# Kernel tuning notes

Hardware: AMD Instinct MI355X
Metric: run time of the kernel (lower is better)

Reference implementation:

```python
"""Hybrid decoder trunk: 2 layers with interleaved + parallel token mixers and a macaron SwiGLU channel mixer.

Layer l (pre-RMSNorm before every sub-layer, plain residual adds):
  h += 0.5 * SwiGLU_a(norm(h))
  even l: h += W_out [ dilated sliding-window attention heads (LongNet mixture of dilations)
                       || MoBA block-sparse attention heads ]  (one combined q/k/v projection)
  odd l : h += differential attention (Diff-Transformer) with one combined q/k/v projection
  h += 0.5 * SwiGLU_b(norm(h))
final RMSNorm.  All mixers are causal; rotary positions (theta 10000, full head dim) on q/k.

Inputs:  x (BATCH, SEQ, D_MODEL) float32 plus per-layer stacked weights.
Output:  (BATCH, SEQ, D_MODEL).
"""
import math
import jax, jax.numpy as jnp
from jax import lax

D_MODEL = 2048
BATCH = 2
SEQ = 8192
DEPTH = 2

HEAD_DIM = 128
N_HEADS_A = D_MODEL // (2 * HEAD_DIM)
N_HEADS_B = D_MODEL // (2 * HEAD_DIM)
WIDTH_A = N_HEADS_A * HEAD_DIM
WIDTH_B = N_HEADS_B * HEAD_DIM
DILATED_BRANCHES = ((128, 1), (512, 4), (2048, 16))
DIL_BLOCK = 128
MOBA_BLOCK = 256
MOBA_TOPK = 3
MOBA_Q_CHUNK = 64
N_HEADS_C = D_MODEL // (2 * HEAD_DIM)
D_FF = 256 * (-(-(8 * D_MODEL // 3) // 256))
ROPE_THETA = 10000.0
NORM_EPS = 1e-6
SUBLN_EPS = 1e-5
DENSE_Q_BLOCK = 128
NEG_INF = -1e30
N_EVEN = (DEPTH + 1) // 2
N_ODD = DEPTH // 2


def rmsnorm(x, g, eps=NORM_EPS):
    xf = x.astype(jnp.float32)
    y = xf * lax.rsqrt(jnp.mean(xf * xf, axis=-1, keepdims=True) + eps)
    return (y * g.astype(jnp.float32)).astype(x.dtype)


def rope(x):
    S, D = x.shape[-2], x.shape[-1]
    half = D // 2
    inv_freq = ROPE_THETA ** (-jnp.arange(half, dtype=jnp.float32) / half)
    ang = jnp.arange(S, dtype=jnp.float32)[:, None] * inv_freq[None, :]
    cos, sin = jnp.cos(ang), jnp.sin(ang)
    xf = x.astype(jnp.float32)
    x1, x2 = xf[..., :half], xf[..., half:]
    return jnp.concatenate([x1 * cos - x2 * sin, x2 * cos + x1 * sin], axis=-1).astype(x.dtype)


def swiglu(x, w_in, w_out):
    g, u = jnp.split(x @ w_in, 2, axis=-1)
    return (jax.nn.silu(g) * u) @ w_out


def dilated_branch(q, k, v, window, dilation):
    """Causal dilated window: query t attends t, t-d, t-2d, ... down to t-window.
    q,k,v (B,H,S,D). Returns normalised output (B,H,S,D) f32 and log-denominator (B,H,S) f32."""
    B, H, S, D = q.shape
    L = S // dilation
    reach = window // dilation
    Q = DIL_BLOCK
    nblk = -(-L // Q)
    Lp = nblk * Q

    def strided_blocks(t):
        t = t.reshape(B, H, L, dilation, D).transpose(0, 1, 3, 2, 4)
        t = jnp.pad(t, ((0, 0), (0, 0), (0, 0), (0, Lp - L), (0, 0)))
        return t.reshape(B, H, dilation, nblk, Q, D)

    def with_prev(t):
        prev = jnp.pad(t[:, :, :, :-1], ((0, 0), (0, 0), (0, 0), (1, 0), (0, 0), (0, 0)))
        return jnp.concatenate([prev, t], axis=4)

    qb = strided_blocks(q)
    kw = with_prev(strided_blocks(k))
    vw = with_prev(strided_blocks(v))
    qi = jnp.arange(Q)[:, None] + Q
    kj = jnp.arange(2 * Q)[None, :]
    dist = qi - kj
    blk = jnp.arange(nblk)[:, None, None]
    mask = (dist >= 0) & (dist <= reach) & (blk * Q + kj - Q >= 0)
    s = jnp.einsum('bhrnqd,bhrnkd->bhrnqk', qb, kw).astype(jnp.float32) * (D ** -0.5)
    s = jnp.where(mask, s, NEG_INF)
    m = jnp.max(s, axis=-1, keepdims=True)
    p = jnp.exp(s - m)
    den = jnp.sum(p, axis=-1, keepdims=True)
    o = jnp.einsum('bhrnqk,bhrnkd->bhrnqd', p / den, vw.astype(jnp.float32))
    lse = (m + jnp.log(den))[..., 0]
    o = o.reshape(B, H, dilation, Lp, D)[:, :, :, :L].transpose(0, 1, 3, 2, 4).reshape(B, H, S, D)
    lse = lse.reshape(B, H, dilation, Lp)[:, :, :, :L].transpose(0, 1, 3, 2).reshape(B, H, S)
    return o, lse


def dilated_mixture(q, k, v):
    outs, lses = zip(*[dilated_branch(q, k, v, w, d) for (w, d) in DILATED_BRANCHES])
    wts = jax.nn.softmax(jnp.stack(lses, axis=0), axis=0)
    return jnp.sum(wts[..., None] * jnp.stack(outs, axis=0), axis=0).astype(q.dtype)


def moba_attention(q, k, v):
    """MoBA: each query picks top-k fully-past 256-blocks by q . mean(k_block), plus its own block (causal).
    q,k,v (B,H,S,D) -> (B,H,S,D)."""
    B, H, S, D = q.shape
    T = MOBA_BLOCK
    nb = -(-S // T)
    Sp = nb * T
    pad = ((0, 0), (0, 0), (0, Sp - S), (0, 0))
    kp, vp = jnp.pad(k, pad), jnp.pad(v, pad)
    kb, vb = kp.reshape(B, H, nb, T, D), vp.reshape(B, H, nb, T, D)
    k_mean = jnp.mean(kb.astype(jnp.float32), axis=3)
    q_blk = jnp.arange(S) // T
    past = jnp.arange(nb)[None, :] < q_blk[:, None]
    gate = jnp.einsum('bhsd,bhnd->bhsn', q.astype(jnp.float32), k_mean)
    gate = jnp.where(past, gate, NEG_INF)
    top = min(MOBA_TOPK, nb)
    _, sel = lax.top_k(gate, top)
    sel_ok = sel < q_blk[:, None]
    C = MOBA_Q_CHUNK
    nq = S // C

    def chunks(t):
        return jnp.moveaxis(t.reshape(B, H, nq, C, *t.shape[3:]), 2, 0)

    bi = jnp.arange(B)[:, None, None, None]
    hi = jnp.arange(H)[None, :, None, None]
    scale = D ** -0.5

    def step(args):
        qc, sc, okc, c = args
        k_sel = kb[bi, hi, sc]
        v_sel = vb[bi, hi, sc]
        own = (c * C) // T
        k_own = lax.dynamic_slice_in_dim(kp, own * T, T, axis=2)
        v_own = lax.dynamic_slice_in_dim(vp, own * T, T, axis=2)
        s_sel = jnp.einsum('bhqd,bhqjtd->bhqjt', qc, k_sel).astype(jnp.float32) * scale
        s_sel = jnp.where(okc[..., None], s_sel, NEG_INF).reshape(B, H, C, top * T)
        qpos = c * C + jnp.arange(C)
        kpos = own * T + jnp.arange(T)
        s_own = jnp.einsum('bhqd,bhtd->bhqt', qc, k_own).astype(jnp.float32) * scale
        s_own = jnp.where(kpos[None, :] <= qpos[:, None], s_own, NEG_INF)
        p = jax.nn.softmax(jnp.concatenate([s_sel, s_own], axis=-1), axis=-1).astype(v.dtype)
        p_sel = p[..., :top * T].reshape(B, H, C, top, T)
        p_own = p[..., top * T:]
        return (jnp.einsum('bhqjt,bhqjtd->bhqd', p_sel, v_sel)
                + jnp.einsum('bhqt,bhtd->bhqd', p_own, v_own))

    o = lax.map(step, (chunks(q), chunks(sel), chunks(sel_ok), jnp.arange(nq)))
    return jnp.moveaxis(o, 0, 2).reshape(B, H, S, D)


def even_mixer(h, w_in, w_out):
    B, S, _ = h.shape
    qa, ka, va, qb, kb, vb = jnp.split(
        h @ w_in, [WIDTH_A, 2 * WIDTH_A, 3 * WIDTH_A, 3 * WIDTH_A + WIDTH_B, 3 * WIDTH_A + 2 * WIDTH_B], axis=-1)

    def heads(t, n):
        return t.reshape(B, S, n, HEAD_DIM).transpose(0, 2, 1, 3)

    o_a = dilated_mixture(rope(heads(qa, N_HEADS_A)), rope(heads(ka, N_HEADS_A)), heads(va, N_HEADS_A))
    o_b = moba_attention(rope(heads(qb, N_HEADS_B)), rope(heads(kb, N_HEADS_B)), heads(vb, N_HEADS_B))
    o = jnp.concatenate([o_a, o_b.astype(o_a.dtype)], axis=1)
    return o.transpose(0, 2, 1, 3).reshape(B, S, WIDTH_A + WIDTH_B) @ w_out


def diff_attention(q1, q2, k1, k2, v, lam):
    """Causal (softmax(q1 k1^T) - lam * softmax(q2 k2^T)) v, swept over 128-query blocks.
    q*,k* (B,H,S,d), v (B,H,S,2d) -> (B,H,S,2d)."""
    B, H, S, d = q1.shape
    Q = DENSE_Q_BLOCK
    nq = S // Q
    kpos = jnp.arange(S)
    scale = d ** -0.5

    def blocks(t):
        return jnp.moveaxis(t.reshape(B, H, nq, Q, d), 2, 0)

    def step(args):
        a, b, c = args
        qpos = c * Q + jnp.arange(Q)
        mask = kpos[None, :] <= qpos[:, None]
        s1 = jnp.where(mask, jnp.einsum('bhqd,bhkd->bhqk', a, k1).astype(jnp.float32) * scale, NEG_INF)
        s2 = jnp.where(mask, jnp.einsum('bhqd,bhkd->bhqk', b, k2).astype(jnp.float32) * scale, NEG_INF)
        w = jax.nn.softmax(s1, axis=-1) - lam * jax.nn.softmax(s2, axis=-1)
        return jnp.einsum('bhqk,bhke->bhqe', w.astype(v.dtype), v)

    o = lax.map(step, (blocks(q1), blocks(q2), jnp.arange(nq)))
    return jnp.moveaxis(o, 0, 2).reshape(B, H, S, 2 * d)


def diff_mixer(h, w_in, w_out, lq1, lk1, lq2, lk2, subln_g, lambda_init):
    B, S, _ = h.shape
    H, d = N_HEADS_C, HEAD_DIM
    q, k, v = jnp.split(h @ w_in, 3, axis=-1)
    q = rope(q.reshape(B, S, H, 2, d).transpose(0, 2, 3, 1, 4))
    k = rope(k.reshape(B, S, H, 2, d).transpose(0, 2, 3, 1, 4))
    v = v.reshape(B, S, H, 2 * d).transpose(0, 2, 1, 3)
    f32 = jnp.float32
    lam = (jnp.exp(jnp.sum(lq1.astype(f32) * lk1.astype(f32)))
           - jnp.exp(jnp.sum(lq2.astype(f32) * lk2.astype(f32))) + lambda_init)
    o = diff_attention(q[:, :, 0], q[:, :, 1], k[:, :, 0], k[:, :, 1], v, lam)
    o = rmsnorm(o, subln_g, SUBLN_EPS) * (1.0 - lambda_init)
    return o.transpose(0, 2, 1, 3).reshape(B, S, H * 2 * d) @ w_out


def lambda_init_fn(layer):
    return 0.8 - 0.6 * math.exp(-0.3 * layer)


def setup_inputs(seed: int = 0) -> dict:
    key = jax.random.key(seed)
    ks = iter(jax.random.split(key, 24))

    def nrm(shape, fan_in):
        return jax.random.normal(next(ks), shape, jnp.float32) * fan_in ** -0.5

    def gain(shape):
        return 1.0 + 0.02 * jax.random.normal(next(ks), shape, jnp.float32)

    def small(shape):
        return 0.1 * jax.random.normal(next(ks), shape, jnp.float32)

    w_even = 3 * (WIDTH_A + WIDTH_B)
    w_odd = 3 * N_HEADS_C * 2 * HEAD_DIM
    return {
        "x": jax.random.normal(next(ks), (BATCH, SEQ, D_MODEL), jnp.float32),
        "ffa_norm": gain((DEPTH, D_MODEL)),
        "ffa_w_in": nrm((DEPTH, D_MODEL, 2 * D_FF), D_MODEL),
        "ffa_w_out": nrm((DEPTH, D_FF, D_MODEL), D_FF),
        "mix_norm": gain((DEPTH, D_MODEL)),
        "even_w_in": nrm((N_EVEN, D_MODEL, w_even), D_MODEL),
        "even_w_out": nrm((N_EVEN, WIDTH_A + WIDTH_B, D_MODEL), WIDTH_A + WIDTH_B),
        "odd_w_in": nrm((N_ODD, D_MODEL, w_odd), D_MODEL),
        "odd_w_out": nrm((N_ODD, N_HEADS_C * 2 * HEAD_DIM, D_MODEL), N_HEADS_C * 2 * HEAD_DIM),
        "lambda_q1": small((N_ODD, HEAD_DIM)),
        "lambda_k1": small((N_ODD, HEAD_DIM)),
        "lambda_q2": small((N_ODD, HEAD_DIM)),
        "lambda_k2": small((N_ODD, HEAD_DIM)),
        "subln_norm": gain((N_ODD, 2 * HEAD_DIM)),
        "ffb_norm": gain((DEPTH, D_MODEL)),
        "ffb_w_in": nrm((DEPTH, D_MODEL, 2 * D_FF), D_MODEL),
        "ffb_w_out": nrm((DEPTH, D_FF, D_MODEL), D_FF),
        "final_norm": gain((D_MODEL,)),
    }


def reference(x, ffa_norm, ffa_w_in, ffa_w_out, mix_norm, even_w_in, even_w_out, odd_w_in, odd_w_out,
              lambda_q1, lambda_k1, lambda_q2, lambda_k2, subln_norm, ffb_norm, ffb_w_in, ffb_w_out,
              final_norm):
    h = x
    for l in range(DEPTH):
        i = l // 2
        h = h + 0.5 * swiglu(rmsnorm(h, ffa_norm[l]), ffa_w_in[l], ffa_w_out[l])
        hn = rmsnorm(h, mix_norm[l])
        if l % 2 == 0:
            h = h + even_mixer(hn, even_w_in[i], even_w_out[i])
        else:
            h = h + diff_mixer(hn, odd_w_in[i], odd_w_out[i], lambda_q1[i], lambda_k1[i],
                               lambda_q2[i], lambda_k2[i], subln_norm[i], lambda_init_fn(l))
        h = h + 0.5 * swiglu(rmsnorm(h, ffb_norm[l]), ffb_w_in[l], ffb_w_out[l])
    return rmsnorm(h, final_norm)
```

## Files before the change

### kernel.hip

```cpp
#include <hip/hip_runtime.h>
#include <hip/hip_cooperative_groups.h>
#include <cstdio>
#include <cstdint>
namespace cg = cooperative_groups;
namespace pg8 {
#define PG8_LAS __attribute__((address_space(3)))
typedef unsigned short bf16_t;
typedef short bf16x8 __attribute__((ext_vector_type(8)));
typedef float f32x4 __attribute__((ext_vector_type(4)));
typedef unsigned u32x4 __attribute__((ext_vector_type(4)));
constexpr int BM = 256, BK = 64, HALF = 128, HTB = HALF * BK * 2  , STAGE_BYTES = 8 * HTB, NXCD = 8, WGM = 8;

__host__ __device__ __forceinline__ int lds_byte(int r, int c) { const int st = (r >> 4) * 2 + (c >> 5), rr = r & 15, cc = c & 31, ob = rr * 64 + cc * 2; return st * 1024 + (ob ^ (((ob >> 9) & 1) << 5)); }
__host__ __device__ __forceinline__ void stage_rc(int b, int& R, int& C) { const int st = b / 1024, sb = b % 1024, swz = sb ^ (((sb >> 9) & 1) << 5); R = (st >> 1) * 16 + swz / 64; C = (st & 1) * 32 + (swz % 64) / 2; }
__host__ __device__ __forceinline__ int perm32(int rho) { const int n = rho >> 4, i = rho & 15; return 8 * (i >> 2) + 4 * n + (i & 3); }

struct Unit { int pm, pn; };
struct Gemm { const bf16_t* A; const bf16_t* Bt; int M, N, K; };

struct StaticOrder {
    int nM, nN, nwg, G, c;
    __host__ __device__ void init(int M, int N, int G_, int c_) { nM = M / BM; nN = N / BM; nwg = nM * nN; G = G_; c = c_; }
    __host__ __device__ bool next(int i, Unit& u) const {
        const long L = (long)i * G + c; if (L >= nwg) return false;
// ... 198 lines not shown
typedef unsigned short bf16_t;
typedef short bf16x8 __attribute__((ext_vector_type(8)));
typedef short s16x4 __attribute__((ext_vector_type(4)));
typedef float f32x4 __attribute__((ext_vector_type(4)));
typedef float f32x16 __attribute__((ext_vector_type(16)));
typedef unsigned u32x4 __attribute__((ext_vector_type(4)));
typedef unsigned u32x2 __attribute__((ext_vector_type(2)));

constexpr int SEQ = 8192, DM = 2048, MTOK = 16384, DFF = 5632, NQKV = 6144, HD = 128;
constexpr size_t SZ_WIN = (size_t)2 * DFF * DM * 2, SZ_WOUT = (size_t)DM * DFF * 2, SZ_WMIN = (size_t)NQKV * DM * 2, SZ_WMOUT = (size_t)DM * DM * 2;
constexpr size_t WS_FFA_IN = 0, WS_FFA_OUT = WS_FFA_IN + 2 * SZ_WIN, WS_FFB_IN = WS_FFA_OUT + 2 * SZ_WOUT, WS_FFB_OUT = WS_FFB_IN + 2 * SZ_WIN;
constexpr size_t WS_MIX_IN = WS_FFB_OUT + 2 * SZ_WOUT, WS_MIX_OUT = WS_MIX_IN + 2 * SZ_WMIN;
constexpr size_t WS_XN = WS_MIX_OUT + 2 * SZ_WMOUT;
constexpr size_t WS_BIG = WS_XN + (size_t)MTOK * DM * 2;
constexpr size_t WS_ATT = WS_BIG + (size_t)MTOK * NQKV * 2;
constexpr size_t WS_PART = WS_ATT + (size_t)MTOK * DM * 2;
constexpr size_t WS_LSE = WS_PART + (size_t)3 * MTOK * 1024 * 2;
constexpr size_t WS_ROPE = WS_LSE + (size_t)3 * MTOK * 8 * 4;
constexpr size_t WS_KMEAN = WS_ROPE + (size_t)2 * SEQ * 64 * 4;
constexpr size_t WS_CTL = WS_KMEAN + (size_t)2 * 8 * 32 * 128 * 4, CTL_BYTES = 16384;
constexpr size_t WS_END = WS_CTL + CTL_BYTES;

#ifndef REP_ATT
#define REP_ATT 1
#endif
#ifndef REP_DIL
#define REP_DIL REP_ATT
#endif
#ifndef REP_MOBA
#define REP_MOBA REP_ATT
#endif
#ifndef REP_DIFF
#define REP_DIFF REP_ATT
#endif
#ifndef REP_PRO
#define REP_PRO 1
#endif
#ifndef REP_SWI
#define REP_SWI 1
#endif
#ifndef REP_QKV
#define REP_QKV 1
#endif
#ifndef REP_NORM
#define REP_NORM 1
#endif
#ifndef REP_RES
#define REP_RES 1
#endif
#ifndef REP_SYNC
#define REP_SYNC 1
#endif
#define GSYNC() do { for (int rs_ = 0; rs_ < REP_SYNC; ++rs_) { int l_; asm volatile("v_mbcnt_lo_u32_b32 %0, -1, 0\n\tv_mbcnt_hi_u32_b32 %0, -1, %0" : "=v"(l_)); xcd_barrier(xbar, (l_ + wave_s * 64) == 0); } } while (0)
constexpr int LDS_BYTES = 135168;

struct Params {
    const float* in[18];
    float* out; unsigned char* ws;
};

__device__ __forceinline__ unsigned f2bf(float f) { unsigned u = __builtin_bit_cast(unsigned, f); return (u + 0x7fffu + ((u >> 16) & 1u)) >> 16; }
__device__ __forceinline__ unsigned pk2(float lo, float hi) { return f2bf(lo) | (f2bf(hi) << 16); }
__device__ __forceinline__ float bf2f(unsigned short b) { return __builtin_bit_cast(float, (unsigned)b << 16); }
__device__ __forceinline__ int shfl_xor_i(int v, int o, int lane) { return __builtin_amdgcn_ds_bpermute((lane ^ o) << 2, v); }
__device__ __forceinline__ float shfl_xor_f(float v, int o, int lane) { return __int_as_float(__builtin_amdgcn_ds_bpermute((lane ^ o) << 2, __float_as_int(v))); }
__device__ __forceinline__ float wave_sum(float v, int lane) {
#pragma unroll
    for (int o = 1; o < 64; o <<= 1) v += shfl_xor_f(v, o, lane);
    return v;
}

template <int MODE>
__device__ __forceinline__ int src_col(int n, unsigned long long ropemask) {
    if (MODE == 0) return n;
    if (MODE == 1) { const int pn = n >> 8, cc = n & 255; return cc < 128 ? pn * 128 + cc : DFF + pn * 128 + (cc - 128); }
    const int hg = n >> 7, p = n & 127;
    if ((ropemask >> hg) & 1ull) return hg * 128 + ((p & 1) ? 64 + (p >> 1) : (p >> 1));
    return n;
}
template <int MODE>
__device__ __forceinline__ void transpose_items(const float* W, int K, int N, bf16_t* WT, unsigned long long ropemask, LAS float* scr, int gw, int NGW, int lane) {
    const int nblk = N / 32, nitems = (K / 64) * nblk;
    for (int item = gw; item < nitems; item += NGW) {
        const int kb = item / nblk, nb = item % nblk, k0 = 64 * kb, n0 = 32 * nb;
        const int sc = src_col<MODE>(n0 + (lane & 31), ropemask);
#pragma unroll
        for (int i = 0; i < 32; ++i) { const int kk = 2 * i + (lane >> 5); scr[kk * 33 + (lane & 31)] = W[(size_t)(k0 + kk) * N + sc]; }
        asm volatile("s_waitcnt lgkmcnt(0)" ::: "memory");
        const int c = lane & 7;
#pragma unroll
        for (int j = 0; j < 4; ++j) { const int n = (lane >> 3) + 8 * j; const LAS float* s = scr + (8 * c) * 33 + n;
            u32x4 o; o.x = pk2(s[0 * 33], s[1 * 33]); o.y = pk2(s[2 * 33], s[3 * 33]); o.z = pk2(s[4 * 33], s[5 * 33]); o.w = pk2(s[6 * 33], s[7 * 33]);
            *(u32x4*)(WT + (size_t)(n0 + n) * K + k0 + 8 * c) = o; }
        asm volatile("s_waitcnt lgkmcnt(0)" ::: "memory");
    }
}

template <bool OUT_F32>
__device__ __forceinline__ void norm_phase(const float* src, const float* gain, void* dst, int gw, int NGW, int lane) {
    f32x4 g[8];
#pragma unroll
    for (int j = 0; j < 8; ++j) g[j] = ((const f32x4*)gain)[lane + 64 * j];
    for (int row = gw; row < MTOK; row += 2 * NGW) {
        const f32x4* xr0 = (const f32x4*)(src + (size_t)row * DM) + lane;
        const int rowb = (row + NGW < MTOK) ? row + NGW : row;
        const f32x4* xr1 = (const f32x4*)(src + (size_t)rowb * DM) + lane;
        f32x4 v0[8], v1[8]; float s0 = 0.f, s1 = 0.f;
// ... 188 lines not shown
            ATT_BAR();
        }
    }
#undef ATT_BAR
#undef ATT_ROW
#undef ATT_ISSUE_K
#undef ATT_ISSUE_V
#undef ATT_COMMIT_K
#undef ATT_COMMIT_V
}

__device__ __forceinline__ void zero_state(f32x16 (&O)[4], float& m, float& l) {
#pragma unroll
    for (int b = 0; b < 4; ++b)
#pragma unroll
        for (int e = 0; e < 16; ++e) O[b][e] = 0.f;
    m = NEG; l = 0.f;
}
__device__ __forceinline__ void store_o(const f32x16 (&O)[4], float scale, bf16_t* dst, int hi) {
#pragma unroll
    for (int b = 0; b < 4; ++b)
#pragma unroll
        for (int g = 0; g < 4; ++g) { u32x2 w; w.x = cvtpk(O[b][4 * g] * scale, O[b][4 * g + 1] * scale); w.y = cvtpk(O[b][4 * g + 2] * scale, O[b][4 * g + 3] * scale);
            *(u32x2*)(dst + 32 * b + 8 * g + 4 * hi) = w; }
}

struct TSDil {
    static constexpr bool CLAMP = true;
    int k0, qlo, qpos;
    __device__ __forceinline__ int n() const { return 6; }
    __device__ __forceinline__ int kstart(int t) const { return k0 + 64 * t; }
    __device__ __forceinline__ bool active(int t) const { const int ks = k0 + 64 * t; return ks <= qlo + 31 && ks + 63 >= qlo - 128; }
    __device__ __forceinline__ bool need_mask(int) const { return true; }
    __device__ __forceinline__ bool valid(int, int, int kpos) const { const int d = qpos - kpos; return d >= 0 && d <= 128 && kpos >= 0; }
};
struct TSCausal {
    static constexpr bool CLAMP = false;
    int nt, qpos, wqhi;
    __device__ __forceinline__ int n() const { return nt; }
    __device__ __forceinline__ int kstart(int t) const { return 64 * t; }
    __device__ __forceinline__ bool active(int t) const { return 64 * t <= wqhi; }
    __device__ __forceinline__ bool need_mask(int t) const { return 64 * t + 63 > wqhi - 31; }
    __device__ __forceinline__ bool valid(int, int, int kpos) const { return kpos <= qpos; }
};
struct TSMoba {
    static constexpr bool CLAMP = false;
    const LAS int* list; int nt, qb, qpos, wqhi; unsigned wmask, lmask, amask;
    __device__ __forceinline__ int n() const { return nt; }
    __device__ __forceinline__ int kstart(int t) const { return list[t]; }
    __device__ __forceinline__ bool active(int t) const { const int ks = list[t], blk = ks >> 8; return blk == qb ? ks <= wqhi : ((wmask >> blk) & 1u) != 0u; }
    __device__ __forceinline__ bool need_mask(int t) const { const int ks = list[t], blk = ks >> 8; return blk == qb ? ks + 63 > wqhi - 31 : ((amask >> blk) & 1u) == 0u; }
    __device__ __forceinline__ bool valid(int, int ks, int kpos) const { const int blk = ks >> 8; return blk == qb ? kpos <= qpos : ((lmask >> blk) & 1u) != 0u; }
};
}

#define XB_TMO      128
#define XB_XCNT(j)  (256  + 64 * (j))
#define XB_XSUB(j)  (1280 + 64 * (j))
#define XB_XGEN(j)  (2304 + 64 * (j))
#define XB_TOP      3328
#define XB_TOPGEN   3392
#define XCD_BAR_WORDS 3456
#define XB_SPIN_CAP (1u << 22)

__device__ __forceinline__ unsigned xb_ld(unsigned* p)              { return __hip_atomic_load(p, __ATOMIC_RELAXED, __HIP_MEMORY_SCOPE_AGENT); }
__device__ __forceinline__ unsigned xb_add(unsigned* p, unsigned v) { return __hip_atomic_fetch_add(p, v, __ATOMIC_RELAXED, __HIP_MEMORY_SCOPE_AGENT); }
__device__ __forceinline__ unsigned xb_xcc_id() { return (unsigned)__builtin_amdgcn_s_getreg((3 << 11) | 20) & 0xFu; }
#define XB_SPIN(cond, bar) do { unsigned _sp = 0; while (cond) { __builtin_amdgcn_s_sleep(1); \
    if ((++_sp & 255u) == 0u) { if (xb_ld(&(bar)[XB_TMO])) break; if (_sp > XB_SPIN_CAP) { atomicAdd(&(bar)[XB_TMO], 1u); break; } } } } while (0)

struct XcdBarrier {
    unsigned* bar; unsigned x;
    volatile LAS unsigned* st;
};

__device__ __forceinline__ XcdBarrier xcd_barrier_post(unsigned* bar, volatile LAS unsigned* st, const bool t0) {
    XcdBarrier b; b.bar = bar; b.x = xb_xcc_id(); b.st = st;
    if (t0) (void)xb_add(&bar[XB_XCNT(b.x)], 1u);
    return b;
}
__device__ __forceinline__ void xcd_barrier_complete(unsigned* bar, unsigned x, unsigned& nloc, unsigned& nx) {
    const unsigned G = gridDim.x * gridDim.y * gridDim.z;
    unsigned sum, cnt, mine, sp = 0u;
    for (;;) {
        sum = 0u; cnt = 0u; mine = 0u;
#pragma unroll
        for (unsigned j = 0; j < 16; ++j) { const unsigned c = xb_ld(&bar[XB_XCNT(j)]); sum += c; cnt += (c > 0u) ? 1u : 0u; mine = (j == x) ? c : mine; }
        if (sum == G) break;
        __builtin_amdgcn_s_sleep(1);
        if ((++sp & 255u) == 0u) { if (xb_ld(&bar[XB_TMO])) break; if (sp > XB_SPIN_CAP) { atomicAdd(&bar[XB_TMO], 1u); break; } }
    }
    nloc = mine > 0u ? mine : 1u; nx = cnt > 0u ? cnt : 1u;
}

__device__ __forceinline__ void xcd_barrier(const XcdBarrier& b, const bool t0) {
    asm volatile("s_waitcnt vmcnt(0)" ::: "memory");
    __syncthreads();
    if (t0) {
        unsigned* bar = b.bar;
        __builtin_amdgcn_s_waitcnt(0);
        unsigned nloc = b.st[0], nx = b.st[1];
        if (nloc == 0u) { xcd_barrier_complete(bar, b.x, nloc, nx); b.st[0] = nloc; b.st[1] = nx; }
        const unsigned old = xb_add(&bar[XB_XSUB(b.x)], 1u);
        const unsigned gen = old / nloc;
        if (old + 1u == (gen + 1u) * nloc) {
            __builtin_amdgcn_fence(__ATOMIC_RELEASE, "agent");
            asm volatile("s_waitcnt vmcnt(0)" ::: "memory");
            const unsigned og = xb_add(&bar[XB_TOP], 1u);
            const unsigned tg = og / nx;
            if (og + 1u == (tg + 1u) * nx) xb_add(&bar[XB_TOPGEN], 1u);
            else XB_SPIN(xb_ld(&bar[XB_TOPGEN]) == tg, bar);
            __builtin_amdgcn_fence(__ATOMIC_ACQUIRE, "agent");
            xb_add(&bar[XB_XGEN(b.x)], 1u);
            asm volatile("s_waitcnt vmcnt(0)" ::: "memory");
        } else {
            XB_SPIN(xb_ld(&bar[XB_XGEN(b.x)]) == gen, bar);
            __builtin_amdgcn_fence(__ATOMIC_ACQUIRE, "agent");
            asm volatile("s_waitcnt vmcnt(0)" ::: "memory");
        }
    }
    __syncthreads();
}

#define AS4 __attribute__((address_space(4)))
#define PHASE_WS() const AS4 unsigned char* ka_ = (const AS4 unsigned char*)__builtin_amdgcn_kernarg_segment_ptr(); asm volatile("" : "+s"(ka_)); unsigned char* ws = *(unsigned char* const AS4*)(ka_ + 152)
#define PIN(i) (*(const float* const AS4*)(ka_ + 8 * (i)))
#define XIN PIN(0)
#define HBUF (*(float* const AS4*)(ka_ + 144))
__global__ void __launch_bounds__(512) fwd_megakernel(Params P) {
    extern __shared__ __attribute__((aligned(16))) unsigned char lds_raw[];
    LAS unsigned char* lds = (LAS unsigned char*)lds_raw;
    cg::grid_group grid = cg::this_grid();
    grid.sync();
    const int G = gridDim.x, bx = blockIdx.x, NGW = G * 8;
    const int wave_s = __builtin_amdgcn_readfirstlane((int)threadIdx.x >> 6);
#define PHASE_IDS() PHASE_WS(); int tid; asm volatile("v_mbcnt_lo_u32_b32 %0, -1, 0\n\tv_mbcnt_hi_u32_b32 %0, -1, %0" : "=v"(tid)); tid += wave_s * 64; const int lane = tid & 63, wave = wave_s, hi = lane >> 5, gw = bx * 8 + wave; (void)hi; (void)gw; (void)lane
    volatile LAS unsigned* xst = (volatile LAS unsigned*)(lds + 131072);
    { int l_; asm volatile("v_mbcnt_lo_u32_b32 %0, -1, 0\n\tv_mbcnt_hi_u32_b32 %0, -1, %0" : "=v"(l_)); if ((l_ + wave_s * 64) < 2) xst[l_] = 0u; }
    __syncthreads();
    XcdBarrier xbar;
    { int l_; asm volatile("v_mbcnt_lo_u32_b32 %0, -1, 0\n\tv_mbcnt_hi_u32_b32 %0, -1, %0" : "=v"(l_)); PHASE_WS(); xbar = xcd_barrier_post((unsigned*)(ws + WS_CTL), xst, (l_ + wave_s * 64) == 0); }
#define XN ((bf16_t*)(ws + WS_XN))
#define BIG ((bf16_t*)(ws + WS_BIG))
#define ATT ((bf16_t*)(ws + WS_ATT))
#define PART ((bf16_t*)(ws + WS_PART))
#define LSE ((float*)(ws + WS_LSE))
#define COS ((float*)(ws + WS_ROPE))
#define SIN (COS + SEQ * 64)
#define KMEAN ((float*)(ws + WS_KMEAN))
    constexpr unsigned long long ROPE_EVEN = 0x000000FFFF00FFFFull;
    constexpr unsigned long long ROPE_ODD = 0x00000000FFFFFFFFull;

    {
        PHASE_IDS();
        LAS float* scr = (LAS float*)(lds + wave * 8448);
#ifndef NO_TRANSP
        for (int rep = 0; rep < REP_PRO; ++rep) {
        for (int l = 0; l < 2; ++l) {
            transpose_items<1>(PIN(2) + (size_t)l * DM * 2 * DFF, DM, 2 * DFF, (bf16_t*)(ws + WS_FFA_IN + l * SZ_WIN), 0, scr, gw, NGW, lane);
            transpose_items<0>(PIN(3) + (size_t)l * DFF * DM, DFF, DM, (bf16_t*)(ws + WS_FFA_OUT + l * SZ_WOUT), 0, scr, gw, NGW, lane);
            transpose_items<1>(PIN(15) + (size_t)l * DM * 2 * DFF, DM, 2 * DFF, (bf16_t*)(ws + WS_FFB_IN + l * SZ_WIN), 0, scr, gw, NGW, lane);
            transpose_items<0>(PIN(16) + (size_t)l * DFF * DM, DFF, DM, (bf16_t*)(ws + WS_FFB_OUT + l * SZ_WOUT), 0, scr, gw, NGW, lane);
        }
        transpose_items<2>(PIN(5), DM, NQKV, (bf16_t*)(ws + WS_MIX_IN), ROPE_EVEN, scr, gw, NGW, lane);
        transpose_items<2>(PIN(7), DM, NQKV, (bf16_t*)(ws + WS_MIX_IN + SZ_WMIN), ROPE_ODD, scr, gw, NGW, lane);
        transpose_items<0>(PIN(6), DM, DM, (bf16_t*)(ws + WS_MIX_OUT), 0, scr, gw, NGW, lane);
        transpose_items<0>(PIN(8), DM, DM, (bf16_t*)(ws + WS_MIX_OUT + SZ_WMOUT), 0, scr, gw, NGW, lane);
        }
#endif
#ifndef NO_ROPETAB
        for (int idx = bx * 512 + tid; idx < SEQ * 64; idx += G * 512) {
            const int pos = idx >> 6, j = idx & 63;
            const float inv = (float)pow(10000.0, -(double)j / 64.0);
            const float ang = (float)pos * inv;
            const double a = (double)ang, n = rint(a * 0.15915494309189535);
            const double r = (a - n * 6.283185307179586) - n * 2.4492935982947064e-16;
            COS[idx] = (float)cos(r); SIN[idx] = (float)sin(r);
        }
#endif
        norm_phase<false>(XIN, PIN(1), XN, gw, NGW, lane);
    }
    GSYNC();

    for (int layer = 0; layer < 2; ++layer) {
        {
            PHASE_WS();
            pg8::Gemm g{XN, (const bf16_t*)(ws + WS_FFA_IN + layer * SZ_WIN), MTOK, 2 * DFF, DM}; pg8::StaticOrder S; { int g_ = G, b_ = bx; asm volatile("" : "+s"(g_), "+s"(b_)); S.init(MTOK, 2 * DFF, g_, b_); }
            pg8::EpiSwiGLU E{BIG, DFF};
#ifndef NO_EPISWIGLU
            for (int rep = 0; rep < REP_SWI; ++rep) pg8::gemm_phase<pg8::EpiSwiGLU, pg8::StaticOrder, true, true>(lds, g, S, E, wave_s);
// ... 9 lines not shown
            pg8::gemm_phase<pg8::EpiResid, pg8::StaticOrder, true, true>(lds, g, S, E, wave_s);
#endif
        }
        GSYNC();
        { PHASE_IDS(); for (int rep = 0; rep < REP_NORM; ++rep) norm_phase<false>(HBUF, PIN(4) + layer * DM, XN, gw, NGW, lane); }
        GSYNC();
        {
            PHASE_WS();
            pg8::Gemm g{XN, (const bf16_t*)(ws + WS_MIX_IN + layer * SZ_WMIN), MTOK, NQKV, DM}; pg8::StaticOrder S; { int g_ = G, b_ = bx; asm volatile("" : "+s"(g_), "+s"(b_)); S.init(MTOK, NQKV, g_, b_); }
            pg8::EpiQKV E{BIG, NQKV, COS, SIN, layer == 0 ? ROPE_EVEN : ROPE_ODD};
#ifndef NO_EPIQKV
            for (int rep = 0; rep < REP_QKV; ++rep) pg8::gemm_phase<pg8::EpiQKV, pg8::StaticOrder, true, true>(lds, g, S, E, wave_s);
#endif
        }
        GSYNC();
        if (layer == 0) {
            PHASE_IDS();
            for (int rep = 0; rep < REP_DIL; ++rep) {
            for (int it = bx; it < 512; it += G) {
                const int b = it >> 8, h = (it >> 5) & 7, blk = it & 31, c = tid & 127, rg = tid >> 7;
                const bf16_t* kp = BIG + (size_t)(b * SEQ + blk * 256 + rg * 64) * NQKV + 4096 + h * 128 + c;
                float s = 0.f;
                for (int r = 0; r < 64; ++r) s += bf2f(kp[(size_t)r * NQKV]);
                LAS float* red = (LAS float*)lds;
                red[rg * 128 + c] = s; __syncthreads();
                if (tid < 128) KMEAN[(size_t)it * 128 + tid] = (red[tid] + red[128 + tid] + red[256 + tid] + red[384 + tid]) * (1.0f / 256.0f);
                __syncthreads();
            }
#ifndef NO_DIL
            for (int un = bx; un < 1536; un += G) {
                const int u = un & 31, br = (un >> 5) % 3, bh = un / 96, b = bh >> 3, h = bh & 7;
                const int dl = br == 0 ? 1 : (br == 1 ? 4 : 16);
                const int upr = 32 / dl, res = u / upr, ub = u % upr;
                const long row0 = (long)b * SEQ + res;
                const int qlo = 256 * ub + 32 * wave, qpos = qlo + (lane & 31);
                bf16x8 qf[8]; att::load_q(qf, BIG + h * 128, row0 + (long)qpos * dl, hi);
                f32x16 O[4]; float m, l; att::zero_state(O, m, l);
                att::TSDil ts{256 * ub - 128, qlo, qpos};
                att::flash_pass(lds, BIG + 1024 + h * 128, BIG + 2048 + h * 128, row0, dl, qf, ts, O, m, l, tid);
                l = att::xhalf_sum(l);
                const long grow = row0 + (long)qpos * dl;
                att::store_o(O, 1.0f / l, PART + ((size_t)br * MTOK + grow) * 1024 + h * 128, hi);
                if (hi == 0) LSE[((size_t)br * MTOK + grow) * 8 + h] = m + log2f(l);
            }
#endif
            }
        } else {
            PHASE_IDS();
#ifndef NO_DIFF
            const float lam_init = 0.35550906759096927f;
            float d1 = 0.f, d2 = 0.f;
            for (int i = 0; i < 128; ++i) { d1 += PIN(9)[i] * PIN(10)[i]; d2 += PIN(11)[i] * PIN(12)[i]; }
            const float lam = __uint_as_float(__builtin_amdgcn_readfirstlane(__float_as_uint(expf(d1) - expf(d2) + lam_init)));
            float* park = (float*)PART + (size_t)bx * 3 * 64 * 512;
            for (int rep = 0; rep < REP_DIFF; ++rep)
            for (int un = bx; un < 512; un += G) {
                const int sel = un & 255, bh = sel >> 4, qb = (un < 256) ? 31 - (sel & 15) : (sel & 15), b = bh >> 3, h = bh & 7;
                const long row0 = (long)b * SEQ;
                const int qlo = 256 * qb + 32 * wave, qpos = qlo + (lane & 31);
                f32x16 O[4]; float m, l; float ss = 0.f;
#pragma unroll 1
                for (int pass = 0; pass < 4; ++pass) {
                    const int pr = pass & 1, hf = pass >> 1;
                    bf16x8 qf[8]; att::load_q(qf, BIG + h * 256 + pr * 128, row0 + qpos, hi);
                    att::zero_state(O, m, l);
                    att::TSCausal ts{4 * (qb + 1), qpos, qlo + 31};
                    att::flash_pass(lds, BIG + 2048 + h * 256 + pr * 128, BIG + 4096 + h * 256 + hf * 128, row0, 1, qf, ts, O, m, l, tid);
                    l = att::xhalf_sum(l);
                    const float il = 1.0f / l;
                    f32x4* pk = (f32x4*)(park + (size_t)hf * 64 * 512 + (size_t)tid * 64);
                    if (pr == 0) {
#pragma unroll
                        for (int bb = 0; bb < 4; ++bb)
#pragma unroll
                            for (int g4 = 0; g4 < 4; ++g4) pk[bb * 4 + g4] = (f32x4){O[bb][4 * g4], O[bb][4 * g4 + 1], O[bb][4 * g4 + 2], O[bb][4 * g4 + 3]} * il;
                    } else {
#pragma unroll
                        for (int bb = 0; bb < 4; ++bb)
#pragma unroll
                            for (int g4 = 0; g4 < 4; ++g4) { const f32x4 pv = pk[bb * 4 + g4];
#pragma unroll
                                for (int i = 0; i < 4; ++i) { const float v = pv[i] - lam * (O[bb][4 * g4 + i] * il); O[bb][4 * g4 + i] = v; ss += v * v; } }
                        if (hf == 0) {
#pragma unroll
                            for (int bb = 0; bb < 4; ++bb)
#pragma unroll
                                for (int g4 = 0; g4 < 4; ++g4) pk[bb * 4 + g4] = (f32x4){O[bb][4 * g4], O[bb][4 * g4 + 1], O[bb][4 * g4 + 2], O[bb][4 * g4 + 3]};
                        }
                    }
                }
                ss = att::xhalf_sum(ss);
                const float rs = (1.0f - lam_init) / sqrtf(ss * (1.0f / 256.0f) + 1e-5f);
                const float* sg = PIN(13);
                bf16_t* dst = ATT + (size_t)(row0 + qpos) * DM + h * 256;
#pragma unroll
                for (int half = 1; half >= 0; --half) {
                    if (half == 0) {
#pragma unroll
                        for (int bb = 0; bb < 4; ++bb)
#pragma unroll
                            for (int g4 = 0; g4 < 4; ++g4) { const f32x4 pv = ((const f32x4*)(park + (size_t)tid * 64))[bb * 4 + g4];
#pragma unroll
                                for (int i = 0; i < 4; ++i) O[bb][4 * g4 + i] = pv[i]; }
                    }
#pragma unroll
                    for (int bb = 0; bb < 4; ++bb)
#pragma unroll
                        for (int g4 = 0; g4 < 4; ++g4) {
                            const f32x4 ga = *(const f32x4*)(sg + half * 128 + 32 * bb + 8 * g4 + 4 * hi);
#pragma unroll
                            for (int i = 0; i < 4; ++i) O[bb][4 * g4 + i] *= ga[i];
                        }
                    att::store_o(O, rs, dst + half * 128, hi);
                }
                __syncthreads();
            }
#endif
        }
        GSYNC();
        if (layer == 0) {
            PHASE_IDS();
            for (int rep = 0; rep < REP_MOBA; ++rep) {
            for (int idx = bx * 512 + tid; idx < MTOK * 128; idx += G * 512) {
                const int row = idx >> 7, h = (idx >> 4) & 7, ch = idx & 15;
                float L[3]; u32x4 pv[3];
#pragma unroll
                for (int br = 0; br < 3; ++br) { L[br] = LSE[((size_t)br * MTOK + row) * 8 + h]; pv[br] = *(const u32x4*)(PART + ((size_t)br * MTOK + row) * 1024 + h * 128 + ch * 8); }
                const float mx = fmaxf(L[0], fmaxf(L[1], L[2]));
                float w[3]; float sw = 0.f;
#pragma unroll
                for (int br = 0; br < 3; ++br) { w[br] = __builtin_amdgcn_exp2f(L[br] - mx); sw += w[br]; }
                const float isw = 1.0f / sw;
                float o[8];
#pragma unroll
                for (int i = 0; i < 8; ++i) o[i] = 0.f;
#pragma unroll
                for (int br = 0; br < 3; ++br) { const float wb = w[br] * isw;
#pragma unroll
                    for (int i = 0; i < 4; ++i) { const unsigned wd = pv[br][i]; o[2 * i] += wb * bf2f((unsigned short)(wd & 0xffffu)); o[2 * i + 1] += wb * bf2f((unsigned short)(wd >> 16)); } }
                u32x4 r; r.x = pk2(o[0], o[1]); r.y = pk2(o[2], o[3]); r.z = pk2(o[4], o[5]); r.w = pk2(o[6], o[7]);
                *(u32x4*)(ATT + (size_t)row * DM + h * 128 + ch * 8) = r;
            }
#ifndef NO_MOBA
            LAS float* kmL = (LAS float*)(lds + 77824);
            LAS unsigned* selL = (LAS unsigned*)(lds + 94208);
            LAS unsigned* wmL = (LAS unsigned*)(lds + 95232);
            LAS int* listL = (LAS int*)(lds + 95296);
            for (int un = bx; un < 512; un += G) {
                const int sel = un & 255, bh = sel >> 4, qb = (un < 256) ? 31 - (sel & 15) : (sel & 15), b = bh >> 3, h = bh & 7;
                const long row0 = (long)b * SEQ;
                for (int i = tid; i < qb * 128; i += 512) kmL[i] = KMEAN[(size_t)(bh * 32) * 128 + i];
                __syncthreads();
                {
                    const int q = tid >> 1, part = tid & 1;
                    const bf16_t* qp = BIG + (size_t)(row0 + qb * 256 + q) * NQKV + 3072 + h * 128 + 64 * part;
                    float qv[64];
#pragma unroll
                    for (int c = 0; c < 8; ++c) { const u32x4 w = *(const u32x4*)(qp + 8 * c);
#pragma unroll
                        for (int i = 0; i < 4; ++i) { qv[8 * c + 2 * i] = bf2f((unsigned short)(w[i] & 0xffffu)); qv[8 * c + 2 * i + 1] = bf2f((unsigned short)(w[i] >> 16)); } }
                    float v0 = -3e38f, v1 = -3e38f, v2 = -3e38f; int i0 = -1, i1 = -1, i2 = -1;
                    for (int j = 0; j < qb; ++j) {
                        const LAS float* km = kmL + j * 128 + 64 * part; float d = 0.f;
#pragma unroll
                        for (int i = 0; i < 64; ++i) d += qv[i] * km[i];
                        d += shfl_xor_f(d, 1, lane);
                        if (d > v0) { v2 = v1; i2 = i1; v1 = v0; i1 = i0; v0 = d; i0 = j; }
                        else if (d > v1) { v2 = v1; i2 = i1; v1 = d; i1 = j; }
// ... 92 lines not shown
```

Before: 7.552 ms.

## Warp-specialize differential attention into QK/softmax and PV wave groups

Adds a diff_pass routine where half of the block's waves load K, compute QK scores and softmax, then hand probabilities through LDS to the other half. The other half loads V and accumulates PV for both 128-wide V halves at once, so the four passes per head become two. Query blocks shrink to 128 rows, with 1024 work units per batch-head instead of 512. The aim is to overlap the score and PV work and to stop computing QK twice for the two V halves. The cost is more LDS, extra barriers per tile, and a cross-group sum for the sub-LN norm.

```diff
diff --git a/kernel.hip b/kernel.hip
--- a/kernel.hip
+++ b/kernel.hip
@@ -274,7 +274,7 @@
 #define REP_SYNC 1
 #endif
 #define GSYNC() do { for (int rs_ = 0; rs_ < REP_SYNC; ++rs_) { int l_; asm volatile("v_mbcnt_lo_u32_b32 %0, -1, 0\n\tv_mbcnt_hi_u32_b32 %0, -1, %0" : "=v"(l_)); xcd_barrier(xbar, (l_ + wave_s * 64) == 0); } } while (0)
-constexpr int LDS_BYTES = 135168;
+constexpr int LDS_BYTES = 153600;
 
 struct Params {
     const float* in[18];
@@ -569,6 +569,145 @@
     __device__ __forceinline__ bool need_mask(int t) const { const int ks = list[t], blk = ks >> 8; return blk == qb ? ks + 63 > wqhi - 31 : ((amask >> blk) & 1u) == 0u; }
     __device__ __forceinline__ bool valid(int, int ks, int kpos) const { const int blk = ks >> 8; return blk == qb ? kpos <= qpos : ((lmask >> blk) & 1u) != 0u; }
 };
+
+constexpr int VS2 = 576, VB2 = 64 * VS2, DP_V = 2 * KBYTES, DP_P = DP_V + 2 * VB2, DP_PW = 5120, DP_PSLOT = 4 * DP_PW, DP_END = DP_P + 2 * DP_PSLOT;
+__device__ __forceinline__ void diff_pass(LAS unsigned char* lds, const bf16_t* Kp, const bf16_t* Vp, const bf16_t* Qp, const int row0, const int qb, f32x16 (&O)[4], float& inv_l, const int tid) {
+#define DP_BAR() do { asm volatile("s_waitcnt lgkmcnt(0)" ::: "memory"); __builtin_amdgcn_s_barrier(); asm volatile("" ::: "memory"); } while (0)
+    const int lane = tid & 63, hi = lane >> 5, grp = __builtin_amdgcn_readfirstlane(tid >> 8), pw = __builtin_amdgcn_readfirstlane(tid >> 6) & 3;
+    const int nt = 2 * (qb + 1), qlo = 128 * qb + 32 * pw, qpos = qlo + (lane & 31), wqhi = qlo + 31;
+    LAS unsigned char* pbase = lds + DP_P + pw * DP_PW + lane * 16;
+    const int vro = (4 * hi + ((lane & 15) >> 2)) * VS2 + (((lane >> 4) & 1) * 16 + (lane & 3) * 4) * 2 + grp * 256;
+#pragma unroll
+    for (int b = 0; b < 4; ++b)
+#pragma unroll
+        for (int e = 0; e < 16; ++e) O[b][e] = 0.f;
+#define DP_PV(tau_, Pf_) do { const LAS unsigned char* vb_ = lds + DP_V + ((tau_) & 1) * VB2 + vro; s16x4 fl_[2][4], fh_[2][4]; \
+        _Pragma("unroll") for (int b_ = 0; b_ < 4; ++b_) { fl_[0][b_] = vtr(vb_ + b_ * 64); fh_[0][b_] = vtr(vb_ + 8 * VS2 + b_ * 64); } \
+        __builtin_amdgcn_sched_barrier(0); \
+        _Pragma("unroll") for (int q_ = 0; q_ < 4; ++q_) { \
+            if (q_ < 3) { _Pragma("unroll") for (int b_ = 0; b_ < 4; ++b_) { fl_[(q_ + 1) & 1][b_] = vtr(vb_ + (16 * (q_ + 1)) * VS2 + b_ * 64); fh_[(q_ + 1) & 1][b_] = vtr(vb_ + (16 * (q_ + 1) + 8) * VS2 + b_ * 64); } } \
+            _Pragma("unroll") for (int b_ = 0; b_ < 4; ++b_) { const s16x4 lo_ = fl_[q_ & 1][b_], hh_ = fh_[q_ & 1][b_]; \
+                const bf16x8 vf_ = (bf16x8){lo_[0], lo_[1], lo_[2], lo_[3], hh_[0], hh_[1], hh_[2], hh_[3]}; \
+                O[b_] = __builtin_amdgcn_mfma_f32_32x32x16_bf16(vf_, Pf_[q_], O[b_], 0, 0, 0); } \
+            __builtin_amdgcn_sched_barrier(0); } } while (0)
+    if (grp == 0) {
+        int sr = tid >> 4, sc16 = tid & 15;
+        u32x4 kreg[4];
+#define DP_KOFF(t_, i_) (((unsigned)(row0 + 64 * (t_) + sr + 16 * (i_)) * (unsigned)NQKV + (unsigned)(sc16 * 8)) * 2u)
+#define DP_ISSUE_K(t_) do { if ((t_) < nt) { _Pragma("unroll") for (int i_ = 0; i_ < 4; ++i_) kreg[i_] = *(const u32x4*)((const char*)Kp + DP_KOFF(t_, i_)); } } while (0)
+#define DP_COMMIT_K(t_) do { if ((t_) < nt) { _Pragma("unroll") for (int i_ = 0; i_ < 4; ++i_) *(LAS u32x4*)(lds + ((t_) & 1) * KBYTES + (sr + 16 * i_) * KSTR + sc16 * 16) = kreg[i_]; } } while (0)
+        bf16x8 qf[8]; load_q(qf, Qp, (long)row0 + qpos, hi);
+        DP_ISSUE_K(0); DP_COMMIT_K(0); DP_ISSUE_K(1);
+        DP_BAR();
+        const int kro = (lane & 31) * KSTR + hi * 16;
+        f32x16 s0, s1; bf16x8 P[4]; float m = NEG, l = 0.f;
+#pragma unroll
+        for (int q = 0; q < 4; ++q) P[q] = (bf16x8){0, 0, 0, 0, 0, 0, 0, 0};
+        for (int tau = -1; tau < nt; ++tau) {
+            asm volatile("" : "+v"(sr), "+v"(sc16));
+            if (tau >= 0 && 64 * tau <= wqhi) DP_PV(tau, P);
+#pragma unroll
+            for (int e = 0; e < 16; ++e) { s0[e] = 0.f; s1[e] = 0.f; }
+            const int t = tau + 1;
+            const bool act = t < nt && 64 * t <= wqhi;
+            if (act) {
+                const LAS unsigned char* kb = lds + (t & 1) * KBYTES + kro;
+                bf16x8 fk[2][4];
+#pragma unroll
+                for (int j = 0; j < 2; ++j) { fk[0][2 * j] = *(const LAS bf16x8*)(kb + j * 32); fk[0][2 * j + 1] = *(const LAS bf16x8*)(kb + 32 * KSTR + j * 32); }
+                __builtin_amdgcn_sched_barrier(0);
+#pragma unroll
+                for (int c2 = 0; c2 < 4; ++c2) {
+                    if (c2 < 3) {
+#pragma unroll
+                        for (int j = 0; j < 2; ++j) { fk[(c2 + 1) & 1][2 * j] = *(const LAS bf16x8*)(kb + (2 * (c2 + 1) + j) * 32); fk[(c2 + 1) & 1][2 * j + 1] = *(const LAS bf16x8*)(kb + 32 * KSTR + (2 * (c2 + 1) + j) * 32); }
+                    }
+#pragma unroll
+                    for (int j = 0; j < 2; ++j) {
+                        s0 = __builtin_amdgcn_mfma_f32_32x32x16_bf16(fk[c2 & 1][2 * j], qf[2 * c2 + j], s0, 0, 0, 0);
+                        s1 = __builtin_amdgcn_mfma_f32_32x32x16_bf16(fk[c2 & 1][2 * j + 1], qf[2 * c2 + j], s1, 0, 0, 0);
+                    }
+                    __builtin_amdgcn_sched_barrier(0);
+                }
+            }
+            DP_COMMIT_K(tau + 2); DP_ISSUE_K(tau + 3);
+            if (act) {
+                const int ks = 64 * t;
+                if (ks + 63 > qlo) {
+#pragma unroll
+                    for (int e = 0; e < 16; ++e) { const int kp0 = ks + crow(e, hi), kp1 = kp0 + 32; s0[e] = kp0 <= qpos ? s0[e] : NEGR; s1[e] = kp1 <= qpos ? s1[e] : NEGR; }
+                }
+                float mxa = max3f(s0[0], s0[1], s1[0]), mxb = max3f(s0[2], s0[3], s1[1]);
+                mxa = max3f(mxa, s1[2], s1[3]);
+#pragma unroll
+                for (int e = 4; e < 16; e += 4) { mxa = max3f(mxa, s0[e], s0[e + 1]); mxb = max3f(mxb, s0[e + 2], s0[e + 3]); mxa = max3f(mxa, s1[e], s1[e + 1]); mxb = max3f(mxb, s1[e + 2], s1[e + 3]); }
+                float mx = max2f(mxa, mxb);
+                mx = xhalf_max(mx);
+                const float mn = max2f(m, mx * SC);
+                const float a = __builtin_amdgcn_exp2f(m - mn);
+                if (__any(mn > m)) {
+                    l *= a; m = mn;
+#pragma unroll
+                    for (int b = 0; b < 4; ++b)
+#pragma unroll
+                        for (int e = 0; e < 16; ++e) O[b][e] *= a;
+                }
+                float ps = 0.f, ps1 = 0.f;
+#pragma unroll
+                for (int e = 0; e < 16; ++e) { s0[e] = __builtin_amdgcn_exp2f(__builtin_fmaf(s0[e], SC, -m)); s1[e] = __builtin_amdgcn_exp2f(__builtin_fmaf(s1[e], SC, -m)); ps += s0[e]; ps1 += s1[e]; }
+                l += ps + ps1;
+                P[0] = pack8(s0, 0); P[1] = pack8(s0, 8); P[2] = pack8(s1, 0); P[3] = pack8(s1, 8);
+                LAS unsigned char* pp = pbase + (t & 1) * DP_PSLOT;
+#pragma unroll
+                for (int q = 0; q < 4; ++q) *(LAS bf16x8*)(pp + q * 1024) = P[q];
+                *(LAS float*)(pp + 4 * 1024) = a;
+            }
+            DP_BAR();
+        }
+        l = xhalf_sum(l);
+        inv_l = 1.0f / l;
+        *(LAS float*)(pbase + 4 * 1024 + 4) = inv_l;
+        DP_BAR();
+#undef DP_KOFF
+#undef DP_ISSUE_K
+#undef DP_COMMIT_K
+    } else {
+        const int ct = tid - 256; int vr = ct >> 5, vc = ct & 31;
+        u32x4 vreg[8];
+#define DP_VOFF(t_, i_) (((unsigned)(row0 + 64 * (t_) + vr + 8 * (i_)) * (unsigned)NQKV + (unsigned)(vc * 8)) * 2u)
+#define DP_ISSUE_V(t_) do { if ((t_) < nt) { _Pragma("unroll") for (int i_ = 0; i_ < 8; ++i_) vreg[i_] = *(const u32x4*)((const char*)Vp + DP_VOFF(t_, i_)); } } while (0)
+#define DP_COMMIT_V(t_) do { if ((t_) < nt) { _Pragma("unroll") for (int i_ = 0; i_ < 8; ++i_) *(LAS u32x4*)(lds + DP_V + ((t_) & 1) * VB2 + (vr + 8 * i_) * VS2 + vc * 16) = vreg[i_]; } } while (0)
+        DP_ISSUE_V(0);
+        DP_BAR();
+        for (int tau = -1; tau < nt; ++tau) {
+            asm volatile("" : "+v"(vr), "+v"(vc));
+            DP_COMMIT_V(tau + 1); DP_ISSUE_V(tau + 2);
+            if (tau >= 0 && 64 * tau <= wqhi) {
+                const LAS unsigned char* pp = pbase + (tau & 1) * DP_PSLOT;
+                bf16x8 P[4];
+#pragma unroll
+                for (int q = 0; q < 4; ++q) P[q] = *(const LAS bf16x8*)(pp + q * 1024);
+                const float a = *(const LAS float*)(pp + 4 * 1024);
+                if (__any(a != 1.0f)) {
+#pragma unroll
+                    for (int b = 0; b < 4; ++b)
+#pragma unroll
+                        for (int e = 0; e < 16; ++e) O[b][e] *= a;
+                }
+                DP_PV(tau, P);
+            }
+            DP_BAR();
+        }
+        DP_BAR();
+        inv_l = *(const LAS float*)(pbase + 4 * 1024 + 4);
+#undef DP_VOFF
+#undef DP_ISSUE_V
+#undef DP_COMMIT_V
+    }
+    DP_BAR();
+#undef DP_PV
+#undef DP_BAR
+}
 }
 
 #define XB_TMO      128
@@ -652,7 +791,7 @@
     const int G = gridDim.x, bx = blockIdx.x, NGW = G * 8;
     const int wave_s = __builtin_amdgcn_readfirstlane((int)threadIdx.x >> 6);
 #define PHASE_IDS() PHASE_WS(); int tid; asm volatile("v_mbcnt_lo_u32_b32 %0, -1, 0\n\tv_mbcnt_hi_u32_b32 %0, -1, %0" : "=v"(tid)); tid += wave_s * 64; const int lane = tid & 63, wave = wave_s, hi = lane >> 5, gw = bx * 8 + wave; (void)hi; (void)gw; (void)lane
-    volatile LAS unsigned* xst = (volatile LAS unsigned*)(lds + 131072);
+    volatile LAS unsigned* xst = (volatile LAS unsigned*)(lds + 152576);
     { int l_; asm volatile("v_mbcnt_lo_u32_b32 %0, -1, 0\n\tv_mbcnt_hi_u32_b32 %0, -1, %0" : "=v"(l_)); if ((l_ + wave_s * 64) < 2) xst[l_] = 0u; }
     __syncthreads();
     XcdBarrier xbar;
@@ -768,68 +907,50 @@
             float d1 = 0.f, d2 = 0.f;
             for (int i = 0; i < 128; ++i) { d1 += PIN(9)[i] * PIN(10)[i]; d2 += PIN(11)[i] * PIN(12)[i]; }
             const float lam = __uint_as_float(__builtin_amdgcn_readfirstlane(__float_as_uint(expf(d1) - expf(d2) + lam_init)));
-            float* park = (float*)PART + (size_t)bx * 3 * 64 * 512;
+            float* park = (float*)PART + (size_t)bx * 64 * 512;
+            LAS float* ssx = (LAS float*)(lds + att::DP_END);
             for (int rep = 0; rep < REP_DIFF; ++rep)
-            for (int un = bx; un < 512; un += G) {
-                const int sel = un & 255, bh = sel >> 4, qb = (un < 256) ? 31 - (sel & 15) : (sel & 15), b = bh >> 3, h = bh & 7;
-                const long row0 = (long)b * SEQ;
-                const int qlo = 256 * qb + 32 * wave, qpos = qlo + (lane & 31);
-                f32x16 O[4]; float m, l; float ss = 0.f;
+            for (int un = bx; un < 1024; un += G) {
+                const int j4 = un >> 8, c8 = un & 255, bh = c8 >> 4, x16 = c8 & 15, b = bh >> 3, h = bh & 7;
+                const int qb = j4 == 0 ? 63 - x16 : (j4 == 1 ? 32 + x16 : (j4 == 2 ? 31 - x16 : x16));
+                const int row0 = b * SEQ;
+                f32x16 O[4]; float inv_l; float ss = 0.f;
 #pragma unroll 1
-                for (int pass = 0; pass < 4; ++pass) {
-                    const int pr = pass & 1, hf = pass >> 1;
-                    bf16x8 qf[8]; att::load_q(qf, BIG + h * 256 + pr * 128, row0 + qpos, hi);
-                    att::zero_state(O, m, l);
-                    att::TSCausal ts{4 * (qb + 1), qpos, qlo + 31};
-                    att::flash_pass(lds, BIG + 2048 + h * 256 + pr * 128, BIG + 4096 + h * 256 + hf * 128, row0, 1, qf, ts, O, m, l, tid);
-                    l = att::xhalf_sum(l);
-                    const float il = 1.0f / l;
-                    f32x4* pk = (f32x4*)(park + (size_t)hf * 64 * 512 + (size_t)tid * 64);
+                for (int pr = 0; pr < 2; ++pr) {
+                    att::diff_pass(lds, BIG + 2048 + h * 256 + pr * 128, BIG + 4096 + h * 256, BIG + h * 256 + pr * 128, row0, qb, O, inv_l, tid);
+                    int tl = tid; asm volatile("" : "+v"(tl));
+                    f32x4* pk = (f32x4*)(park + (size_t)tl * 64);
                     if (pr == 0) {
 #pragma unroll
                         for (int bb = 0; bb < 4; ++bb)
 #pragma unroll
-                            for (int g4 = 0; g4 < 4; ++g4) pk[bb * 4 + g4] = (f32x4){O[bb][4 * g4], O[bb][4 * g4 + 1], O[bb][4 * g4 + 2], O[bb][4 * g4 + 3]} * il;
+                            for (int g4 = 0; g4 < 4; ++g4) pk[bb * 4 + g4] = (f32x4){O[bb][4 * g4], O[bb][4 * g4 + 1], O[bb][4 * g4 + 2], O[bb][4 * g4 + 3]} * inv_l;
                     } else {
 #pragma unroll
                         for (int bb = 0; bb < 4; ++bb)
 #pragma unroll
                             for (int g4 = 0; g4 < 4; ++g4) { const f32x4 pv = pk[bb * 4 + g4];
 #pragma unroll
-                                for (int i = 0; i < 4; ++i) { const float v = pv[i] - lam * (O[bb][4 * g4 + i] * il); O[bb][4 * g4 + i] = v; ss += v * v; } }
-                        if (hf == 0) {
-#pragma unroll
-                            for (int bb = 0; bb < 4; ++bb)
-#pragma unroll
-                                for (int g4 = 0; g4 < 4; ++g4) pk[bb * 4 + g4] = (f32x4){O[bb][4 * g4], O[bb][4 * g4 + 1], O[bb][4 * g4 + 2], O[bb][4 * g4 + 3]};
-                        }
+                                for (int i = 0; i < 4; ++i) { const float v = pv[i] - lam * (O[bb][4 * g4 + i] * inv_l); O[bb][4 * g4 + i] = v; ss += v * v; } }
                     }
                 }
                 ss = att::xhalf_sum(ss);
+                ssx[tid] = ss;
+                __syncthreads();
+                ss += ssx[tid ^ 256];
+                __syncthreads();
                 const float rs = (1.0f - lam_init) / sqrtf(ss * (1.0f / 256.0f) + 1e-5f);
-                const float* sg = PIN(13);
-                bf16_t* dst = ATT + (size_t)(row0 + qpos) * DM + h * 256;
-#pragma unroll
-                for (int half = 1; half >= 0; --half) {
-                    if (half == 0) {
-#pragma unroll
-                        for (int bb = 0; bb < 4; ++bb)
-#pragma unroll
-                            for (int g4 = 0; g4 < 4; ++g4) { const f32x4 pv = ((const f32x4*)(park + (size_t)tid * 64))[bb * 4 + g4];
-#pragma unroll
-                                for (int i = 0; i < 4; ++i) O[bb][4 * g4 + i] = pv[i]; }
+                const int half = tid >> 8;
+                const float* sg = PIN(13) + half * 128;
+#pragma unroll
+                for (int bb = 0; bb < 4; ++bb)
+#pragma unroll
+                    for (int g4 = 0; g4 < 4; ++g4) {
+                        const f32x4 ga = *(const f32x4*)(sg + 32 * bb + 8 * g4 + 4 * hi);
+#pragma unroll
+                        for (int i = 0; i < 4; ++i) O[bb][4 * g4 + i] *= ga[i];
                     }
-#pragma unroll
-                    for (int bb = 0; bb < 4; ++bb)
-#pragma unroll
-                        for (int g4 = 0; g4 < 4; ++g4) {
-                            const f32x4 ga = *(const f32x4*)(sg + half * 128 + 32 * bb + 8 * g4 + 4 * hi);
-#pragma unroll
-                            for (int i = 0; i < 4; ++i) O[bb][4 * g4 + i] *= ga[i];
-                        }
-                    att::store_o(O, rs, dst + half * 128, hi);
-                }
-                __syncthreads();
+                att::store_o(O, rs, ATT + (size_t)(row0 + 128 * qb + 32 * (wave & 3) + (lane & 31)) * DM + h * 256 + half * 128, hi);
             }
 #endif
         }
```

New measurement: 7.258 ms. 1.04x faster.
